# Performance work log

Hardware: AMD Instinct MI355X
Metric: run time of the kernel (lower is better)

Reference implementation:

```python
import math
import jax, jax.numpy as jnp
from jax import lax

D_MODEL = 2048
BATCH = 2
SEQ = 4096
DEPTH = 2

GRID_W = 64
CTX_LEN = 256
D_FF = 5504
N_MOD = 9
CHUNK = 128
A_WIDTH = 1024
A_GROUPS = 8
A_GROUP_DIM = A_WIDTH // A_GROUPS
B_WIDTH = 1024
B_HEAD_DIM = 64
B_HEADS = B_WIDTH // B_HEAD_DIM
DECAY_LORA = 96
ICL_LORA = 96
GATE_LORA = 256
C_HEADS = 8
C_HEAD_DIM = 64
C_WIDTH = C_HEADS * 2 * C_HEAD_DIM
BRANCH_W = 1024
N_BRANCH = 3
PROJ_SIZES = (A_WIDTH, A_WIDTH, 3 * B_WIDTH, GATE_LORA, 2 * DECAY_LORA, 2 * ICL_LORA, 3 * C_WIDTH, N_BRANCH * D_MODEL)
PROJ_W = sum(PROJ_SIZES)
ROPE_BASE = 10000.0
ROPE_AXIS_DIM = C_HEAD_DIM // 2
Q_BLOCK = 128
NORM_EPS = 1e-6
LN_X_EPS = 64e-5


def rms_norm(x, g, eps=NORM_EPS):
    x32 = x.astype(jnp.float32)
    y = x32 * lax.rsqrt(jnp.mean(x32 * x32, axis=-1, keepdims=True) + eps)
    return (y * g.astype(jnp.float32)).astype(x.dtype)


def modulate(h, shift, scale):
    return h * (1 + scale) + shift


def swiglu(h, w_in, w_out):
    gate, up = jnp.split(h @ w_in, 2, axis=-1)
    return (jax.nn.silu(gate) * up) @ w_out


def split_proj(p):
    out, start = [], 0
    for n in PROJ_SIZES:
        out.append(p[..., start:start + n])
        start += n
    return out


def conv3_centered(x, w):
    xp = jnp.pad(x, ((0, 0), (1, 1), (0, 0)))
    return xp[:, :-2] * w[0] + xp[:, 1:-1] * w[1] + xp[:, 2:] * w[2]


def rope_tables(n_tokens, dtype):
    rows = n_tokens // GRID_W
    row = jnp.repeat(jnp.arange(rows), GRID_W).astype(jnp.float32)
    col = jnp.tile(jnp.arange(GRID_W), rows).astype(jnp.float32)
    inv = 1.0 / (ROPE_BASE ** (jnp.arange(0, ROPE_AXIS_DIM, 2, dtype=jnp.float32) / ROPE_AXIS_DIM))
    ar, ac = row[:, None] * inv, col[:, None] * inv
    return tuple(t[:, None, None, :].astype(dtype) for t in (jnp.cos(ar), jnp.sin(ar), jnp.cos(ac), jnp.sin(ac)))


def _rotate(x, cos, sin):
    x1, x2 = jnp.split(x, 2, axis=-1)
    return jnp.concatenate([x1 * cos - x2 * sin, x2 * cos + x1 * sin], axis=-1)


def rope_2d(x, tabs):
    cr, sr, cc, sc = tabs
    return jnp.concatenate([_rotate(x[..., :ROPE_AXIS_DIM], cr, sr), _rotate(x[..., ROPE_AXIS_DIM:], cc, sc)], axis=-1)


def gmlp_branch(pu, pv, v_norm, ws, bs):
    bn, t, _ = pu.shape
    u = jax.nn.gelu(pu)
    v = rms_norm(jax.nn.gelu(pv).reshape(bn, t, A_GROUPS, A_GROUP_DIM), v_norm.reshape(A_GROUPS, A_GROUP_DIM))
    v = v.reshape(bn, t // CHUNK, CHUNK, A_GROUPS, A_GROUP_DIM)
    sv = jnp.einsum('gpq,bnqgc->bnpgc', ws, v) + bs.T[:, :, None]
    return u * sv.reshape(bn, t, A_WIDTH)


def rwkv_prep(p_rkv, p_w, p_a, conv_w, w0, w_up, a0, a_up, k_k, k_a):
    r, k, v = jnp.split(conv3_centered(p_rkv, conv_w), 3, axis=-1)
    bn, t, _ = r.shape
    f32 = jnp.float32
    heads = lambda z: z.astype(f32).reshape(z.shape[:-1] + (B_HEADS, B_HEAD_DIM))
    w_lo = w0 + jnp.einsum('btdr,drc->btdc', jnp.tanh(p_w.reshape(bn, t, 2, DECAY_LORA)), w_up)
    decay = jnp.exp(-jnp.exp(-jax.nn.softplus(-w_lo.astype(f32)) - 0.5))
    a = jax.nn.sigmoid((a0 + jnp.einsum('btdr,drc->btdc', p_a.reshape(bn, t, 2, ICL_LORA), a_up)).astype(f32))
    kk = heads(k * k_k)
    kk = kk * lax.rsqrt(jnp.sum(kk * kk, axis=-1, keepdims=True) + 1e-12)
    k_dir = k.astype(f32)[:, :, None, :] * (1 + (a - 1) * k_a.astype(f32))
    return (heads(r), heads(k_dir), heads(v), kk, heads(decay), heads(a))


def wkv7_scan(s0, decay, k, v, kk, a, r, reverse):
    seqs = (decay, k, v, kk, kk * a) + ((r,) if r is not None else ())
    xs = tuple(jnp.moveaxis(z, 1, 0) for z in seqs)

    def step(s, inp):
        w_t, k_t, v_t, kk_t, b_t = inp[:5]
        sa = jnp.einsum('bhvk,bhk->bhv', s, kk_t)
        s = s * w_t[:, :, None, :] - sa[..., None] * b_t[:, :, None, :] + v_t[..., None] * k_t[:, :, None, :]
        if r is None:
            return s, None
        return s, jnp.einsum('bhvk,bhk->bhv', s, inp[5])

    s, ys = lax.scan(step, s0, xs, reverse=reverse)
    return s, (None if r is None else jnp.moveaxis(ys, 0, 1))


def rwkv_bidirectional(prep_l, prep_c, ctx_out):
    r_l, kd_l, v_l, kk_l, dec_l, a_l = prep_l
    r_c, kd_c, v_c, kk_c, dec_c, a_c = prep_c
    s0 = jnp.zeros((r_l.shape[0], B_HEADS, B_HEAD_DIM, B_HEAD_DIM), jnp.float32)
    o_l, o_c = None, None
    for d in (0, 1):
        rev = d == 1
        s_c, yc_d = wkv7_scan(s0, dec_c[:, :, d], kd_c[:, :, d], v_c, kk_c, a_c[:, :, d], r_c if ctx_out else None, rev)
        _, yl_d = wkv7_scan(s_c, dec_l[:, :, d], kd_l[:, :, d], v_l, kk_l, a_l[:, :, d], r_l, rev)
        o_l = yl_d if o_l is None else o_l + yl_d
        if ctx_out:
            o_c = yc_d if o_c is None else o_c + yc_d
    return o_l, o_c


def rwkv_out(y, prep, p_g, g_up, ln_g, ln_b, r_k, out_dtype):
    r, k_dir, v = prep[0], prep[1], prep[2]
    mu = jnp.mean(y, axis=-1, keepdims=True)
    var = jnp.mean(jnp.square(y - mu), axis=-1, keepdims=True)
    y = (y - mu) * lax.rsqrt(var + LN_X_EPS) * ln_g.reshape(B_HEADS, B_HEAD_DIM) + ln_b.reshape(B_HEADS, B_HEAD_DIM)
    k_bar = 0.5 * (k_dir[:, :, 0] + k_dir[:, :, 1])
    y = y + jnp.sum(r * k_bar * r_k, axis=-1, keepdims=True) * v
    g = jax.nn.sigmoid(p_g) @ g_up
    bn, t = y.shape[:2]
    return y.reshape(bn, t, B_WIDTH).astype(out_dtype) * g


def diff_heads(p):
    q, k, v = jnp.split(p, 3, axis=-1)
    bn, t, _ = p.shape
    return (q.reshape(bn, t, C_HEADS, 2, C_HEAD_DIM), k.reshape(bn, t, C_HEADS, 2, C_HEAD_DIM),
            v.reshape(bn, t, C_HEADS, 2 * C_HEAD_DIM))


def diff_attn(q, k, v, lam):
    s = jnp.einsum('bqhjd,bkhjd->bhjqk', q, k).astype(jnp.float32) * (C_HEAD_DIM ** -0.5)
    p = jax.nn.softmax(s, axis=-1)
    attn = p[:, :, 0] - lam * p[:, :, 1]
    return jnp.einsum('bhqk,bkhe->bqhe', attn.astype(v.dtype), v)


def diff_post(o, subln, lam_init):
    return (rms_norm(o, subln) * (1.0 - lam_init)).reshape(o.shape[0], o.shape[1], C_WIDTH)


def gated_merge(ys, p_gate, b_gate, w_branch, w_out):
    gates = jnp.split(p_gate, N_BRANCH, axis=-1)
    z = jax.nn.sigmoid(gates[0] + b_gate[0]) * (ys[0] @ w_branch[0])
    for i in range(1, N_BRANCH):
        z = z + jax.nn.sigmoid(gates[i] + b_gate[i]) * (ys[i] @ w_branch[i])
    return z @ w_out


def token_mixer(h, hc, lp, lam_init, tabs, ctx_out):
    pl = split_proj(h @ lp['w_in'])
    pc = split_proj(hc @ lp['w_in'])
    ya = gmlp_branch(pl[0], pl[1], lp['gm_v_norm'], lp['gm_ws'], lp['gm_bs'])
    rw_args = (lp['rw_conv'], lp['rw_w0'], lp['rw_w_up'], lp['rw_a0'], lp['rw_a_up'], lp['rw_k_k'], lp['rw_k_a'])
    prep_l = rwkv_prep(pl[2], pl[4], pl[5], *rw_args)
    prep_c = rwkv_prep(pc[2], pc[4], pc[5], *rw_args)
    o_l, o_c = rwkv_bidirectional(prep_l, prep_c, ctx_out)
    out_args = (lp['rw_g_up'], lp['rw_ln_g'], lp['rw_ln_b'], lp['rw_r_k'])
    yb = rwkv_out(o_l, prep_l, pl[3], *out_args, h.dtype)
    lam_v = lp['da_lam'].astype(jnp.float32)
    lam = jnp.exp(jnp.sum(lam_v[0] * lam_v[1])) - jnp.exp(jnp.sum(lam_v[2] * lam_v[3])) + lam_init
    ql, kl, vl = diff_heads(pl[6])
    ql = rope_2d(rms_norm(ql, lp['da_q_norm']), tabs)
    kl = rope_2d(rms_norm(kl, lp['da_k_norm']), tabs)
    qc_raw, kc_raw, vc = diff_heads(pc[6])
    kc = rms_norm(kc_raw, lp['da_k_norm'])
    k_all = jnp.concatenate([kl, kc], axis=1)
    v_all = jnp.concatenate([vl, vc], axis=1)
    bn, t = h.shape[0], h.shape[1]
    nb = t // Q_BLOCK
    qb = jnp.moveaxis(ql.reshape(bn, nb, Q_BLOCK, C_HEADS, 2, C_HEAD_DIM), 1, 0)
    ob = lax.map(lambda qq: diff_attn(qq, k_all, v_all, lam), qb)
    o = jnp.moveaxis(ob, 0, 1).reshape(bn, t, C_HEADS, 2 * C_HEAD_DIM)
    yc = diff_post(o, lp['da_subln'], lam_init)
    y = gated_merge([ya, yb, yc], pl[7], lp['b_gate'], lp['w_branch'], lp['w_out'])
    if not ctx_out:
        return y, None
    ya_c = gmlp_branch(pc[0], pc[1], lp['gm_v_norm'], lp['gm_ws'], lp['gm_bs'])
    yb_c = rwkv_out(o_c, prep_c, pc[3], *out_args, hc.dtype)
    qc = rms_norm(qc_raw, lp['da_q_norm'])
    yc_c = diff_post(diff_attn(qc, kc, vc, lam), lp['da_subln'], lam_init)
    y_ctx = gated_merge([ya_c, yb_c, yc_c], pc[7], lp['b_gate'], lp['w_branch'], lp['w_out'])
    return y, y_ctx


def layer_forward(x, xc, mod, modc, lp, lam_init, tabs, last):
    ada = lambda m, j: m[..., j:j + 1, :]

    def half_ffn(z, m, i, w):
        hn = modulate(rms_norm(z, lp['norm_g'][i]), ada(m, 3 * i), ada(m, 3 * i + 1))
        return z + 0.5 * ada(m, 3 * i + 2) * swiglu(hn, lp['ffn_w_in'][w], lp['ffn_w_out'][w])

    x = half_ffn(x, mod, 0, 0)
    xc = half_ffn(xc, modc, 0, 0)
    h = modulate(rms_norm(x, lp['norm_g'][1]), ada(mod, 3), ada(mod, 4))
    hc = modulate(rms_norm(xc, lp['norm_g'][1]), ada(modc, 3), ada(modc, 4))
    y, yc = token_mixer(h, hc, lp, lam_init, tabs, ctx_out=not last)
    x = x + ada(mod, 5) * y
    x = half_ffn(x, mod, 2, 1)
    if not last:
        xc = xc + ada(modc, 5) * yc
        xc = half_ffn(xc, modc, 2, 1)
    return x, xc


def setup_inputs(seed: int = 0) -> dict:
    key = jax.random.key(seed)
    ks = jax.random.split(key, 32)
    nrm = lambda k, shape, s: jax.random.normal(k, shape, jnp.float32) * s
# ... rest of the reference not shown
```

## Files before the change

kernel.hip:

```cpp
#include <hip/hip_runtime.h>
#include <cstdio>
#include <cstdint>
namespace pg8 {
#define PG8_LAS __attribute__((address_space(3)))
typedef unsigned short bf16_t;
typedef short bf16x8 __attribute__((ext_vector_type(8)));
typedef float f32x4 __attribute__((ext_vector_type(4)));
typedef unsigned u32x4 __attribute__((ext_vector_type(4)));
constexpr int BM = 256, BK = 64, HALF = 128, HTB = HALF * BK * 2  , STAGE_BYTES = 8 * HTB, NXCD = 8, WGM = 8;

__host__ __device__ __forceinline__ int lds_byte(int r, int c) { const int st = (r >> 4) * 2 + (c >> 5), rr = r & 15, cc = c & 31, ob = rr * 64 + cc * 2; return st * 1024 + (ob ^ (((ob >> 9) & 1) << 5)); }
__host__ __device__ __forceinline__ void stage_rc(int b, int& R, int& C) { const int st = b / 1024, sb = b % 1024, swz = sb ^ (((sb >> 9) & 1) << 5); R = (st >> 1) * 16 + swz / 64; C = (st & 1) * 32 + (swz % 64) / 2; }
__host__ __device__ __forceinline__ int perm32(int rho) { const int n = rho >> 4, i = rho & 15; return 8 * (i >> 2) + 4 * n + (i & 3); }

struct Unit { int pm, pn, ks, kn, aux; };
struct Gemm { const bf16_t* A; const bf16_t* Bt; int M, N, K; };

struct StaticOrder {
    int nM, nN, nwg, G, c;
    __host__ __device__ void init(int M, int N, int G_, int c_) { nM = M / BM; nN = N / BM; nwg = nM * nN; G = G_; c = c_; }
    __host__ __device__ bool next(int i, Unit& u) const {
        const long L = (long)i * G + c; if (L >= nwg) return false;
        int wgid = (int)L; { const int q = nwg / NXCD, r = nwg % NXCD, xcd = wgid % NXCD, off = wgid / NXCD; wgid = (xcd < r ? xcd * (q + 1) : r * (q + 1) + (xcd - r) * q) + off; }
        const int nig = WGM * nN, gid = wgid / nig, fm = gid * WGM, gsz = (nM - fm) < WGM ? (nM - fm) : WGM;
// ... 511 lines not shown
            xb_add(&bar[XB_XGEN(b.x)], 1u);
            asm volatile("s_waitcnt vmcnt(0)" ::: "memory");
        } else {
            XB_SPIN(xb_ld(&bar[XB_XGEN(b.x)]) == gen, bar);
            __builtin_amdgcn_fence(__ATOMIC_ACQUIRE, "agent");
            asm volatile("s_waitcnt vmcnt(0)" ::: "memory");
        }
    }
    __syncthreads();
}

struct Args { const float* in[31]; float* out; unsigned char* ws; int ph_lo, ph_hi; };
enum In { I_X = 0, I_C, I_CTX, I_CCTX, I_WADA, I_BADA, I_NORMG, I_FFNIN, I_FFNOUT, I_WIN, I_GMVN, I_GMWS, I_GMBS, I_CONV, I_W0, I_WUP, I_A0, I_AUP, I_GUP, I_KK, I_KA, I_RK, I_LNG, I_LNB,
          I_QN, I_KN, I_LAM, I_SUBLN, I_WBR, I_BGATE, I_WOUT };

__device__ __forceinline__ void ph_ada(const Args& a, LAS unsigned char* lds, int tid, int vcu, int G) {
    LAS float* sc = (LAS float*)lds;
    LAS float* red = sc + 3 * 2048;
    const float* c = a.in[I_C]; const float* cc = a.in[I_CCTX];
    for (int i = tid; i < 3 * 2048; i += NTHR) { const float x = i < 4096 ? c[i] : cc[i - 4096]; sc[i] = x * fsigm(x); }
    __syncthreads();
    const int lane = tid & 63, wave = tid >> 6;
    float* mods = (float*)(a.ws + WS_MODS);
    for (int u = vcu; u < 576; u += G) {
        const int l = u / 288, jc = u % 288, j = jc * 64 + lane;
        const float* W = a.in[I_WADA] + (size_t)l * 2048 * 18432 + j;
        float s0 = 0.f, s1 = 0.f, s2 = 0.f;
        const int k0 = wave * 256;
#pragma unroll 8
        for (int k = 0; k < 256; ++k) { const float w = W[(size_t)(k0 + k) * 18432]; s0 += sc[k0 + k] * w; s1 += sc[2048 + k0 + k] * w; s2 += sc[4096 + k0 + k] * w; }
        red[(wave * 3 + 0) * 64 + lane] = s0; red[(wave * 3 + 1) * 64 + lane] = s1; red[(wave * 3 + 2) * 64 + lane] = s2;
        __syncthreads();
        if (wave < 3) { float s = a.in[I_BADA][(size_t)l * 18432 + j];
#pragma unroll
            for (int w8 = 0; w8 < 8; ++w8) s += red[(w8 * 3 + wave) * 64 + lane];
            mods[(size_t)(l * 3 + wave) * 18432 + j] = s; }
        __syncthreads();
    }
}
__device__ __forceinline__ void transpose_item(const float* W, int N, int sc0, bf16* WT, int Kd, int nd0, int k0, LAS float* scr, int lane, bool permq = false) {
// ... 2 lines not shown
        for (int i = 0; i < 32; ++i) { const int kk = 2 * i + (lane >> 5); scr[kk * 33 + (lane & 31)] = W[(size_t)(k0 + kk) * N + sc0 + (lane & 31)]; }
    } else {
#pragma unroll 8
        for (int i = 0; i < 32; ++i) { const int kk = 2 * i + (lane >> 5); scr[kk * 33 + (lane & 31)] = 0.f; }
    }
    asm volatile("s_waitcnt lgkmcnt(0)" ::: "memory");
    const int c = lane & 7;
#pragma unroll
    for (int j = 0; j < 4; ++j) { const int n = (lane >> 3) + 8 * j;
        const int ns = permq ? (((n & 7) < 4) ? 4 * (n >> 3) + (n & 7) : 16 + 4 * (n >> 3) + (n & 7) - 4) : n;
        const LAS float* s = scr + (8 * c) * 33 + ns;
        v4u o; o.x = pk2(s[0 * 33], s[1 * 33]); o.y = pk2(s[2 * 33], s[3 * 33]); o.z = pk2(s[4 * 33], s[5 * 33]); o.w = pk2(s[6 * 33], s[7 * 33]);
        *(GAS v4u*)(WT + (size_t)(nd0 + n) * Kd + k0 + 8 * c) = o; }
    asm volatile("s_waitcnt lgkmcnt(0)" ::: "memory");
}
__device__ __forceinline__ void ph_weights(const Args& a, LAS unsigned char* lds, int tid, int vcu, int G) {
    const int lane = tid & 63, wave = tid >> 6;
    LAS float* scr = (LAS float*)(lds + wave * 16384);
    const int gw = vcu * NWAVES + wave, NGW = G * NWAVES;
    constexpr int I_F1 = 32 * (FF2 / 32), I_F2 = (FF / 64) * (DM / 32), I_IN = 32 * (PROJP / 32), I_BR = 16 * (DM / 32), I_WO = 32 * (DM / 32);
    constexpr int NITEMS = 4 * I_F1 + 4 * I_F2 + 2 * I_IN + 6 * I_BR + 2 * I_WO;
    unsigned char* ws = a.ws;
    for (int it = gw; it < NITEMS; it += NGW) {
        int r = it;
        if (r < 4 * I_F1) { const int mi = r / I_F1, q = r % I_F1, nb = q % (FF2 / 32), kb = q / (FF2 / 32), nd0 = 32 * nb, pn = nd0 >> 8, rr = nd0 & 255;
            const int sc0 = rr < 128 ? pn * 128 + rr : FF + pn * 128 + (rr - 128);
            transpose_item(a.in[I_FFNIN] + (size_t)mi * DM * FF2, FF2, sc0, (bf16*)(ws + WS_WF1 + (size_t)mi * SZ_WF1), DM, nd0, 64 * kb, scr, lane); continue; }
        r -= 4 * I_F1;
        if (r < 4 * I_F2) { const int mi = r / I_F2, q = r % I_F2, nb = q % (DM / 32), kb = q / (DM / 32);
            transpose_item(a.in[I_FFNOUT] + (size_t)mi * FF * DM, DM, 32 * nb, (bf16*)(ws + WS_WF2 + (size_t)mi * SZ_WF2), FF, 32 * nb, 64 * kb, scr, lane); continue; }
        r -= 4 * I_F2;
        if (r < 2 * I_IN) { const int mi = r / I_IN, q = r % I_IN, nb = q % (PROJP / 32), kb = q / (PROJP / 32), nd0 = 32 * nb, T = nd0 >> 8, cc = nd0 & 255;
            int sc0; bool pq = false;
            if (T <= 21) sc0 = nd0;
            else if (T == 22) sc0 = cc < 128 ? nd0 : -1;
            else if (T <= 30) { sc0 = P_QKV + ((T - 23) * 4 + ((cc >> 5) & 3)) * 64 + (cc >> 7) * 32; pq = true; }
            else if (T <= 34) sc0 = P_QKV + 2048 + (nd0 - 31 * 256);
            else sc0 = P_GATE + (nd0 - 35 * 256);
            transpose_item(a.in[I_WIN] + (size_t)mi * DM * PROJ, PROJ, sc0, (bf16*)(ws + WS_WIN + (size_t)mi * SZ_WIN), DM, nd0, 64 * kb, scr, lane, pq); continue; }
        r -= 2 * I_IN;
        if (r < 6 * I_BR) { const int mi = r / I_BR, q = r % I_BR, nb = q % (DM / 32), kb = q / (DM / 32);
            transpose_item(a.in[I_WBR] + (size_t)mi * 1024 * DM, DM, 32 * nb, (bf16*)(ws + WS_WBR + (size_t)mi * ((size_t)DM * 1024 * 2)), 1024, 32 * nb, 64 * kb, scr, lane); continue; }
        r -= 6 * I_BR;
        { const int mi = r / I_WO, q = r % I_WO, nb = q % (DM / 32), kb = q / (DM / 32);
            transpose_item(a.in[I_WOUT] + (size_t)mi * DM * DM, DM, 32 * nb, (bf16*)(ws + WS_WOUT + (size_t)mi * SZ_WOUT), DM, 32 * nb, 64 * kb, scr, lane); }
    }
    const int gt = vcu * NTHR + tid, NGT = G * NTHR;
    for (int i = gt; i < NLAYER * LOW * (ACTW / 8); i += NGT) {
        const int l = i / (LOW * (ACTW / 8)), q = i % (LOW * (ACTW / 8)), n = q / (ACTW / 8), k0 = (q % (ACTW / 8)) * 8, sec = n >> 10, cc = n & 1023;
        float f[8];
#pragma unroll
        for (int e = 0; e < 8; ++e) { const int k = k0 + e; float v = 0.f;
            if (sec == 0) { if (k < 256) v = a.in[I_GUP][((size_t)l * 256 + k) * 1024 + cc]; }
            else if (sec <= 2) { const int d = sec - 1, kb = 256 + 128 * d; if (k >= kb && k < kb + 96) v = a.in[I_WUP][((size_t)(l * 2 + d) * 96 + (k - kb)) * 1024 + cc]; }
            else { const int d = sec - 3, kb = 512 + 128 * d; if (k >= kb && k < kb + 96) v = a.in[I_AUP][((size_t)(l * 2 + d) * 96 + (k - kb)) * 1024 + cc]; }
            f[e] = v; }
        *(GAS v4u*)((bf16*)(ws + WS_WLO) + ((size_t)l * LOW + n) * ACTW + k0) = pack8(f);
    }
    for (int i = gt; i < 64 * 16; i += NGT) { const int p = i >> 4, ii = i & 15;
        const float inv = exp2f(-(float)(2 * ii) * (1.f / 32.f) * 13.287712379549449f);
        const float rev = (float)p * inv * 0.15915494309189535f;
        float* rt = (float*)(ws + WS_ROPE) + 2 * i; rt[0] = __builtin_amdgcn_cosf(rev); rt[1] = __builtin_amdgcn_sinf(rev); }
}

__device__ __forceinline__ void ph_norm(const float* xl, const float* xc, const float* gain, const float* mods  , int si, bf16* XN, float* xs_out  , const float* part, int nsplit, int nrows, int gw, int NGW, int lane) {
    for (int m = gw; m < nrows; m += NGW) {
        const float* xr = m < NLAT ? xl + (size_t)m * DM : xc + (size_t)(m - NLAT) * DM;
        const int set = m < TSEQ ? 0 : (m < NLAT ? 1 : 2);
        const float* sh = mods + (size_t)(set * NMOD + si) * DM; const float* scl = sh + DM;
        f32x4 v[8]; float ss = 0.f;
#pragma unroll
        for (int j = 0; j < 8; ++j) v[j] = *(const GAS f32x4*)(xr + 4 * lane + 256 * j);
        if (m >= NLAT) {
            if (part != nullptr) for (int s = 0; s < nsplit; ++s) { const float* pr = part + ((size_t)s * NCTX + (m - NLAT)) * DM + 4 * lane;
#pragma unroll
                for (int j = 0; j < 8; ++j) v[j] = v[j] + *(const GAS f32x4*)(pr + 256 * j); }
#pragma unroll
            for (int j = 0; j < 8; ++j) *(GAS f32x4*)(xs_out + (size_t)m * DM + 4 * lane + 256 * j) = v[j];
        }
#pragma unroll
        for (int j = 0; j < 8; ++j) ss += (v[j].x * v[j].x + v[j].y * v[j].y) + (v[j].z * v[j].z + v[j].w * v[j].w);
        const float rinv = 1.f / sqrtf(wave_sum(ss) * (1.f / DM) + 1e-6f);
#pragma unroll
        for (int j = 0; j < 8; ++j) { const int col = 4 * lane + 256 * j;
            const f32x4 g = *(const GAS f32x4*)(gain + col), s1 = *(const GAS f32x4*)(scl + col), s0 = *(const GAS f32x4*)(sh + col);
            const f32x4 o = (v[j] * rinv * g) * (s1 + 1.f) + s0;
            v2u w; w.x = pk2(o.x, o.y); w.y = pk2(o.z, o.w);
            *(GAS v2u*)(XN + (size_t)m * DM + col) = w; }
    }
}

__device__ __forceinline__ void ph_e1(const Args& a, int l, int gt, int NGT) {
    unsigned char* ws = a.ws;
    const bf16* P = (const bf16*)(ws + WS_P);
    bf16* RK = (bf16*)(ws + WS_RKVK);
    const float* cw = a.in[I_CONV] + (size_t)l * 3 * 3072; const float* kkw = a.in[I_KK] + l * 1024;
    for (int i = gt; i < MT * 128; i += NGT) {
        const int m = i >> 7, c0 = (i & 127) * 8;
        const int t = m < NLAT ? (m & (TSEQ - 1)) : ((m - NLAT) & (TCTX - 1)), tl = m < NLAT ? TSEQ : TCTX;
        const bool hp = t > 0, hn = t < tl - 1;
        float rkv[3][8];
#pragma unroll
        for (int sec = 0; sec < 3; ++sec) {
            const int col = sec * 1024 + c0; const bf16* pc = P + (size_t)m * PROJP + P_RKV + col;
            float x0[8], x1[8], x2[8];
            unpack8(*(const GAS v4u*)pc, x1);
            if (hp) unpack8(*(const GAS v4u*)(pc - PROJP), x0);
            if (hn) unpack8(*(const GAS v4u*)(pc + PROJP), x2);
#pragma unroll
            for (int e = 0; e < 8; ++e) { float v = x1[e] * cw[3072 + col + e]; if (hp) v += x0[e] * cw[col + e]; if (hn) v += x2[e] * cw[2 * 3072 + col + e]; rkv[sec][e] = v; }
        }
        float kk8[8]; float ss = 0.f;
#pragma unroll
        for (int e = 0; e < 8; ++e) { kk8[e] = rkv[1][e] * kkw[c0 + e]; ss += kk8[e] * kk8[e]; }
        ss += __shfl_xor(ss, 1); ss += __shfl_xor(ss, 2); ss += __shfl_xor(ss, 4);
        const float rinv = 1.f / sqrtf(ss + 1e-12f);
        GAS v4u* dst = (GAS v4u*)(RK + (size_t)m * 4096 + c0 * 4);
#pragma unroll
        for (int j = 0; j < 4; ++j) { v4u o; o.x = pk2(rkv[0][2 * j], rkv[1][2 * j]); o.y = pk2(rkv[2][2 * j], kk8[2 * j] * rinv); o.z = pk2(rkv[0][2 * j + 1], rkv[1][2 * j + 1]); o.w = pk2(rkv[2][2 * j + 1], kk8[2 * j + 1] * rinv); dst[j] = o; }
    }
}

__device__ __forceinline__ void ph_gmlp(const Args& a, int l, LAS unsigned char* lds, int tid, int vcu, int G) {
    constexpr int VP = 136;
    LAS bf16* vnT = (LAS bf16*)lds;
    const bf16* P = (const bf16*)(a.ws + WS_P); bf16* YA = (bf16*)(a.ws + WS_Y3);
    const float* vng = a.in[I_GMVN] + l * 1024; const float* wsm = a.in[I_GMWS] + (size_t)l * 8 * 128 * 128; const float* bs = a.in[I_GMBS] + l * 8 * 128;
    const int lane = tid & 63, w = tid >> 6, fr = lane & 15, fq = lane >> 4;
    for (int u = vcu; u < (MT / 128) * 8; u += G) {
        const int n = u >> 3, g = u & 7, m0 = n * 128;
        { const int q = tid >> 2, qt = tid & 3; const bf16* src = P + (size_t)(m0 + q) * PROJP + P_V + g * 128 + qt * 32;
            float v[32]; float ss = 0.f;
#pragma unroll
            for (int j = 0; j < 4; ++j) { float f[8]; unpack8(*(const GAS v4u*)(src + 8 * j), f);
// ... 274 lines not shown
            if (blk > 0) { const LAS float* ypb = (const LAS float*)(lds + SC_Y) + ((blk - 1) & 1) * SC_BLK * 64;
                const int mp = scan_row((blk - 1) * SC_BLK, b, d), y0 = ((d * MT + mp) * 1024 + h * 64) * 4, ystep = (d ? -1 : 1) * 4096;
#pragma unroll
                for (int q = 0; q < 8; ++q) __builtin_amdgcn_raw_buffer_store_b32(__builtin_bit_cast(unsigned, ypb[(8 * hw + q) * 64 + lane]), YSr, lane * 4, y0 + (8 * hw + q) * ystep, 0); }
            if (blk + 1 < NBLK) scan_fill(LOr, RKr, kav, lds + ((blk + 1) & 1) * SC_BUF, blk + 1, b, h, d, hw, lane);
        }
        __syncthreads();
    }
    if (w >= 4) { const int hw = w - 4; const LAS float* ypb = (const LAS float*)(lds + SC_Y) + ((NBLK - 1) & 1) * SC_BLK * 64;
        const int mp = scan_row((NBLK - 1) * SC_BLK, b, d), y0 = ((d * MT + mp) * 1024 + h * 64) * 4, ystep = (d ? -1 : 1) * 4096;
#pragma unroll
        for (int q = 0; q < 8; ++q) __builtin_amdgcn_raw_buffer_store_b32(__builtin_bit_cast(unsigned, ypb[(8 * hw + q) * 64 + lane]), YSr, lane * 4, y0 + (8 * hw + q) * ystep, 0); }
    __syncthreads();
}

__device__ __forceinline__ void ph_rwkv_out(const Args& a, int l, int gt, int NGT) {
    const float* OJ = (const float*)(a.ws + WS_OJ); bf16* YC = (bf16*)(a.ws + WS_Y3) + (size_t)2 * MT * 1024;
    const float* subln = a.in[I_SUBLN] + l * 128;
    float lam, lam_init;
    { const int lane = threadIdx.x & 63; const float* lv = a.in[I_LAM] + l * 256;
      float l1 = lv[lane] * lv[64 + lane], l2 = lv[128 + lane] * lv[192 + lane]; l1 = wave_sum(l1); l2 = wave_sum(l2);
      lam_init = 0.8f - 0.6f * __expf(-0.3f * (float)l); lam = __expf(l1) - __expf(l2) + lam_init; }
    const float* LO = (const float*)(a.ws + WS_R1); const bf16* RK = (const bf16*)(a.ws + WS_RKVK); const float* YS = (const float*)(a.ws + WS_YS);
    bf16* YB = (bf16*)(a.ws + WS_Y3) + (size_t)MT * 1024;
    const float* ka = a.in[I_KA] + l * 1024; const float* rkw = a.in[I_RK] + l * 1024; const float* lng = a.in[I_LNG] + l * 1024; const float* lnb = a.in[I_LNB] + l * 1024;
    for (int i = gt; i < MT * 128; i += NGT) {
        const int m = i >> 7, c0 = (i & 127) * 8;
        float y[8]; float s1 = 0.f;
        { const f32x4 a0 = *(const GAS f32x4*)(YS + (size_t)m * 1024 + c0), a1 = *(const GAS f32x4*)(YS + (size_t)m * 1024 + c0 + 4),
                      b0 = *(const GAS f32x4*)(YS + ((size_t)MT + m) * 1024 + c0), b1 = *(const GAS f32x4*)(YS + ((size_t)MT + m) * 1024 + c0 + 4);
            y[0] = a0.x + b0.x; y[1] = a0.y + b0.y; y[2] = a0.z + b0.z; y[3] = a0.w + b0.w; y[4] = a1.x + b1.x; y[5] = a1.y + b1.y; y[6] = a1.z + b1.z; y[7] = a1.w + b1.w; }
#pragma unroll
        for (int e = 0; e < 8; ++e) s1 += y[e];
        s1 += __shfl_xor(s1, 1); s1 += __shfl_xor(s1, 2); s1 += __shfl_xor(s1, 4);
        const float mu = s1 * (1.f / 64.f); float s2 = 0.f;
#pragma unroll
        for (int e = 0; e < 8; ++e) { y[e] -= mu; s2 += y[e] * y[e]; }
        s2 += __shfl_xor(s2, 1); s2 += __shfl_xor(s2, 2); s2 += __shfl_xor(s2, 4);
        const float rstd = 1.f / sqrtf(s2 * (1.f / 64.f) + 64e-5f);
        float r[8], k[8], v[8];
        { const GAS v4u* rp = (const GAS v4u*)(RK + (size_t)m * 4096 + c0 * 4);
#pragma unroll
          for (int j = 0; j < 4; ++j) { const v4u q = rp[j]; r[2 * j] = bflo(q.x); k[2 * j] = bfhi(q.x); v[2 * j] = bflo(q.y); r[2 * j + 1] = bflo(q.z); k[2 * j + 1] = bfhi(q.z); v[2 * j + 1] = bflo(q.w); } }
        float rk = 0.f;
#pragma unroll
        for (int e = 0; e < 8; ++e) { const int c = c0 + e; const float am = 0.5f * (LO[(size_t)m * LOW + 3072 + c] + LO[(size_t)m * LOW + 4096 + c]);
            rk += r[e] * (k[e] * (1.f + (am - 1.f) * ka[c])) * rkw[c]; }
        rk += __shfl_xor(rk, 1); rk += __shfl_xor(rk, 2); rk += __shfl_xor(rk, 4);
        float o[8];
#pragma unroll
        for (int e = 0; e < 8; ++e) { const int c = c0 + e; o[e] = (y[e] * rstd * lng[c] + lnb[c] + rk * v[e]) * LO[(size_t)m * LOW + c]; }
        *(GAS v4u*)(YB + (size_t)m * 1024 + c0) = pack8(o);
        { const f32x4 p0 = *(const GAS f32x4*)(OJ + (size_t)m * 1024 + c0), p1 = *(const GAS f32x4*)(OJ + (size_t)m * 1024 + c0 + 4),
                      q0 = *(const GAS f32x4*)(OJ + ((size_t)MT + m) * 1024 + c0), q1 = *(const GAS f32x4*)(OJ + ((size_t)MT + m) * 1024 + c0 + 4);
          float d[8]; d[0] = p0.x - lam * q0.x; d[1] = p0.y - lam * q0.y; d[2] = p0.z - lam * q0.z; d[3] = p0.w - lam * q0.w; d[4] = p1.x - lam * q1.x; d[5] = p1.y - lam * q1.y; d[6] = p1.z - lam * q1.z; d[7] = p1.w - lam * q1.w;
          float ss = 0.f;
#pragma unroll
          for (int e = 0; e < 8; ++e) ss += d[e] * d[e];
          ss += __shfl_xor(ss, 1); ss += __shfl_xor(ss, 2); ss += __shfl_xor(ss, 4); ss += __shfl_xor(ss, 8);
          const float rinv = (1.f - lam_init) / sqrtf(ss * (1.f / 128.f) + 1e-6f);
#pragma unroll
          for (int e = 0; e < 8; ++e) d[e] = d[e] * rinv * subln[(c0 & 127) + e];
          *(GAS v4u*)(YC + (size_t)m * 1024 + c0) = pack8(d); }
    }
}

constexpr int PH_PER_LAYER = 13, NPH = 1 + NLAYER * PH_PER_LAYER;
#define IN(k) (lo <= (k) && (k) < hi)
#define SEAM(k) do { if (IN(k) && IN((k) + 1)) xcd_barrier(bar); } while (0)
#ifndef ONLY_PH
// ... 27 lines not shown
        if (INL(3)) REPL(3) ph_norm(XS, XS + (size_t)NLAT * DM, normg + DM, mods, 3, (bf16*)XN, XS, PART, 16, MT, gw, NGW, lane);
        SEAML(3);
        if (INL(4)) REPL(4) { pg8::Gemm g{XN, (const pg8::bf16_t*)(ws + WS_WIN + (size_t)l * SZ_WIN), MT, PROJP, DM}; pg8::StaticOrder S; S.init(MT, PROJP, G, bx);
            pg8::EpiProj E{(pg8::bf16_t*)(ws + WS_P), PROJP, (pg8::bf16_t*)(ws + WS_ACT), (pg8::bf16_t*)(ws + WS_QK), args.in[I_QN] + l * 64, args.in[I_KN] + l * 64, (const float*)(ws + WS_ROPE), NLAT, TSEQ};
            pg8::gemm_phase<pg8::EpiProj, pg8::StaticOrder, true, true>(lds, g, S, E); }
        SEAML(4);
        if (INL(5)) REPL(5) { pg8::Gemm g{(const pg8::bf16_t*)(ws + WS_ACT), (const pg8::bf16_t*)(ws + WS_WLO + (size_t)l * SZ_WLO), MT, LOW, ACTW}; pg8::LoraOrder S; S.init(MT, LOW, G, bx);
            pg8::EpiLora E{(float*)(ws + WS_R1), args.in[I_W0] + l * 2048, args.in[I_A0] + l * 2048}; pg8::gemm_phase<pg8::EpiLora, pg8::LoraOrder, true, true>(lds, g, S, E);
            ph_e1(args, l, gt, NGT); }
        SEAML(5);
        if (INL(6)) REPL(6) {
            if (bx < 64) scan_unit(args, l, bx, lds, tid);
            else { ph_attn(args, !last, (char*)lds_raw, bx - 64, G - 64); __syncthreads(); ph_gmlp(args, l, lds, tid, bx - 64, G - 64); }
        }
        SEAML(6);
        if (INL(7)) REPL(7) ph_rwkv_out(args, l, gt, NGT);
        SEAML(7);
        if (INL(8)) REPL(8) { pg8::Gemm g{(const pg8::bf16_t*)(ws + WS_Y3), (const pg8::bf16_t*)(ws + WS_WBR + (size_t)l * SZ_WBR), 3 * MT, 3 * DM, 1024}; pg8::MergeOrder S{G, bx, MT / 256, last ? NLAT / 256 : MT / 256};
            pg8::EpiMerge E{(const pg8::bf16_t*)(ws + WS_P) + P_GATE2, PROJP, args.in[I_BGATE] + (size_t)l * 3 * DM, (float*)(ws + WS_YS), XN, MT / 256};
            pg8::gemm_phase<pg8::EpiMerge, pg8::MergeOrder, true, true>(lds, g, S, E); }
        SEAML(8);
        if (INL(9)) REPL(9) { pg8::Gemm g{XN, (const pg8::bf16_t*)(ws + WS_WOUT + (size_t)l * SZ_WOUT), MT, DM, DM}; pg8::SplitCtxOrder S{G, vcu, NLAT / 256, last ? 0 : NCTX / 256, 8, DM / 64};
            pg8::EpiResid E{XS, 0L, XS, 0L, mods + 5 * DM, NMOD * DM, 1.0f, NLAT / 256, TSEQ / 256, PART, NCTX};
            pg8::gemm_phase<pg8::EpiResid, pg8::SplitCtxOrder, true, true>(lds, g, S, E); }
        SEAML(9);
        if (INL(10)) REPL(10) ph_norm(XS, XS + (size_t)NLAT * DM, normg + 2 * DM, mods, 6, (bf16*)XN, XS, PART, 8, last ? NLAT : MT, gw, NGW, lane);
        SEAML(10);
        if (INL(11)) REPL(11) { pg8::Gemm g{XN, (const pg8::bf16_t*)(ws + WS_WF1 + (size_t)(l * 2 + 1) * SZ_WF1), MT, FF2, DM}; pg8::StaticOrder S; S.init(last ? NLAT : MT, FF2, G, bx);
            pg8::EpiSwiglu E{Hb, FF}; pg8::gemm_phase<pg8::EpiSwiglu, pg8::StaticOrder, true, true>(lds, g, S, E); }
        SEAML(11);
        if (INL(12)) REPL(12) { pg8::Gemm g{Hb, (const pg8::bf16_t*)(ws + WS_WF2 + (size_t)(l * 2 + 1) * SZ_WF2), MT, DM, FF}; pg8::SplitCtxOrder S{G, vcu, NLAT / 256, last ? 0 : NCTX / 256, 16, FF / 64};
// ... 4 lines not shown
__global__ void __launch_bounds__(NTHR, 2) fwd(Args args) {
    extern __shared__ __attribute__((aligned(16))) unsigned char lds_raw[];
    LAS unsigned char* lds = (LAS unsigned char*)lds_raw;
    const int tid = threadIdx.x, lane = tid & 63, wave = __builtin_amdgcn_readfirstlane(tid >> 6);
    const int G = gridDim.x; const int bx = blockIdx.x; const int vcu = (G % 8 == 0) ? (bx % 8) * (G / 8) + bx / 8 : bx;
    const int gw = vcu * NWAVES + wave, NGW = G * NWAVES, gt = vcu * NTHR + tid, NGT = G * NTHR;
    unsigned char* ws = args.ws;
    volatile LAS unsigned* MISC = (volatile LAS unsigned*)(lds + MISC_OFF);
    for (int u = tid; u < (LDS_BYTES - LDSCTL_OFF) / 4; u += NTHR) ((LAS unsigned*)(lds + LDSCTL_OFF))[u] = 0u;
    __syncthreads();
    const int lo = args.ph_lo, hi = args.ph_hi;
    const bool multi = (hi - lo) > 1;
    XcdBarrier bar; bar.bar = (unsigned*)(ws + WS_CTL) + CW_BAR; bar.x = 0; bar.st = nullptr;
    if (multi) bar = xcd_barrier_post((unsigned*)(ws + WS_CTL) + CW_BAR, MISC + 8);

    if ((ONLY_PH < 0 || ONLY_PH == 100) && IN(0)) REPL(16) { ph_ada(args, lds, tid, vcu, G); __syncthreads(); ph_weights(args, lds, tid, vcu, G); }
    SEAM(0);

    layer_body<0>(args, lds, lds_raw, ws, bar, lo, hi, tid, lane, G, bx, vcu, gw, NGW, gt, NGT);
    layer_body<1>(args, lds, lds_raw, ws, bar, lo, hi, tid, lane, G, bx, vcu, gw, NGW, gt, NGT);
#undef IN
#undef SEAM
}

#ifndef MK_PER_PHASE
#define MK_PER_PHASE 0
#endif
extern "C" void kernel_launch(void* const* d_in, const int* in_sizes, int n_in, void* d_out, int out_size, void* d_ws, size_t ws_size, hipStream_t stream) {
    static int grid = 0;
    if (grid == 0) {
        if (n_in != 31 || in_sizes[0] != NLAT * DM || out_size != NLAT * DM || ws_size < WS_END) {
// ... 20 lines not shown
```

Measured before the change: 5.854 ms.

## Batch loads for ILP in norm, conv and rwkv-out; split setup per layer

Several independent changes. The RMS-norm and conv/normalize phases now process two items per iteration and issue all their loads before computing, to get more loads in flight. The context-row norm uses one wave in four and sums split partials two at a time. The rwkv-out phase hoists all global loads to the loop top and skips context rows in the last layer. The setup phase now runs the ada projection and weight transposes per layer, with the small-table init split into its own function. The extra live vectors raise register pressure, which may reduce occupancy.

```diff
diff --git a/kernel.hip b/kernel.hip
--- a/kernel.hip
+++ b/kernel.hip
@@ -549,7 +549,7 @@
 enum In { I_X = 0, I_C, I_CTX, I_CCTX, I_WADA, I_BADA, I_NORMG, I_FFNIN, I_FFNOUT, I_WIN, I_GMVN, I_GMWS, I_GMBS, I_CONV, I_W0, I_WUP, I_A0, I_AUP, I_GUP, I_KK, I_KA, I_RK, I_LNG, I_LNB,
           I_QN, I_KN, I_LAM, I_SUBLN, I_WBR, I_BGATE, I_WOUT };
 
-__device__ __forceinline__ void ph_ada(const Args& a, LAS unsigned char* lds, int tid, int vcu, int G) {
+__device__ __forceinline__ void ph_ada(const Args& a, int l, LAS unsigned char* lds, int tid, int vcu, int G) {
     LAS float* sc = (LAS float*)lds;
     LAS float* red = sc + 3 * 2048;
     const float* c = a.in[I_C]; const float* cc = a.in[I_CCTX];
@@ -557,8 +557,8 @@
     __syncthreads();
     const int lane = tid & 63, wave = tid >> 6;
     float* mods = (float*)(a.ws + WS_MODS);
-    for (int u = vcu; u < 576; u += G) {
-        const int l = u / 288, jc = u % 288, j = jc * 64 + lane;
+    for (int u = vcu; u < 288; u += G) {
+        const int jc = u, j = jc * 64 + lane;
         const float* W = a.in[I_WADA] + (size_t)l * 2048 * 18432 + j;
         float s0 = 0.f, s1 = 0.f, s2 = 0.f;
         const int k0 = wave * 256;
@@ -591,23 +591,23 @@
         *(GAS v4u*)(WT + (size_t)(nd0 + n) * Kd + k0 + 8 * c) = o; }
     asm volatile("s_waitcnt lgkmcnt(0)" ::: "memory");
 }
-__device__ __forceinline__ void ph_weights(const Args& a, LAS unsigned char* lds, int tid, int vcu, int G) {
+__device__ __forceinline__ void ph_weights(const Args& a, int l, LAS unsigned char* lds, int tid, int vcu, int G) {
     const int lane = tid & 63, wave = tid >> 6;
     LAS float* scr = (LAS float*)(lds + wave * 16384);
     const int gw = vcu * NWAVES + wave, NGW = G * NWAVES;
     constexpr int I_F1 = 32 * (FF2 / 32), I_F2 = (FF / 64) * (DM / 32), I_IN = 32 * (PROJP / 32), I_BR = 16 * (DM / 32), I_WO = 32 * (DM / 32);
-    constexpr int NITEMS = 4 * I_F1 + 4 * I_F2 + 2 * I_IN + 6 * I_BR + 2 * I_WO;
+    constexpr int NITEMS = 2 * I_F1 + 2 * I_F2 + I_IN + 3 * I_BR + I_WO;
     unsigned char* ws = a.ws;
     for (int it = gw; it < NITEMS; it += NGW) {
         int r = it;
-        if (r < 4 * I_F1) { const int mi = r / I_F1, q = r % I_F1, nb = q % (FF2 / 32), kb = q / (FF2 / 32), nd0 = 32 * nb, pn = nd0 >> 8, rr = nd0 & 255;
+        if (r < 2 * I_F1) { const int mi = l * 2 + r / I_F1, q = r % I_F1, nb = q % (FF2 / 32), kb = q / (FF2 / 32), nd0 = 32 * nb, pn = nd0 >> 8, rr = nd0 & 255;
             const int sc0 = rr < 128 ? pn * 128 + rr : FF + pn * 128 + (rr - 128);
             transpose_item(a.in[I_FFNIN] + (size_t)mi * DM * FF2, FF2, sc0, (bf16*)(ws + WS_WF1 + (size_t)mi * SZ_WF1), DM, nd0, 64 * kb, scr, lane); continue; }
-        r -= 4 * I_F1;
-        if (r < 4 * I_F2) { const int mi = r / I_F2, q = r % I_F2, nb = q % (DM / 32), kb = q / (DM / 32);
+        r -= 2 * I_F1;
+        if (r < 2 * I_F2) { const int mi = l * 2 + r / I_F2, q = r % I_F2, nb = q % (DM / 32), kb = q / (DM / 32);
             transpose_item(a.in[I_FFNOUT] + (size_t)mi * FF * DM, DM, 32 * nb, (bf16*)(ws + WS_WF2 + (size_t)mi * SZ_WF2), FF, 32 * nb, 64 * kb, scr, lane); continue; }
-        r -= 4 * I_F2;
-        if (r < 2 * I_IN) { const int mi = r / I_IN, q = r % I_IN, nb = q % (PROJP / 32), kb = q / (PROJP / 32), nd0 = 32 * nb, T = nd0 >> 8, cc = nd0 & 255;
+        r -= 2 * I_F2;
+        if (r < I_IN) { const int mi = l, q = r, nb = q % (PROJP / 32), kb = q / (PROJP / 32), nd0 = 32 * nb, T = nd0 >> 8, cc = nd0 & 255;
             int sc0; bool pq = false;
             if (T <= 21) sc0 = nd0;
             else if (T == 22) sc0 = cc < 128 ? nd0 : -1;
@@ -615,13 +615,16 @@
             else if (T <= 34) sc0 = P_QKV + 2048 + (nd0 - 31 * 256);
             else sc0 = P_GATE + (nd0 - 35 * 256);
             transpose_item(a.in[I_WIN] + (size_t)mi * DM * PROJ, PROJ, sc0, (bf16*)(ws + WS_WIN + (size_t)mi * SZ_WIN), DM, nd0, 64 * kb, scr, lane, pq); continue; }
-        r -= 2 * I_IN;
-        if (r < 6 * I_BR) { const int mi = r / I_BR, q = r % I_BR, nb = q % (DM / 32), kb = q / (DM / 32);
+        r -= I_IN;
+        if (r < 3 * I_BR) { const int mi = l * 3 + r / I_BR, q = r % I_BR, nb = q % (DM / 32), kb = q / (DM / 32);
             transpose_item(a.in[I_WBR] + (size_t)mi * 1024 * DM, DM, 32 * nb, (bf16*)(ws + WS_WBR + (size_t)mi * ((size_t)DM * 1024 * 2)), 1024, 32 * nb, 64 * kb, scr, lane); continue; }
-        r -= 6 * I_BR;
-        { const int mi = r / I_WO, q = r % I_WO, nb = q % (DM / 32), kb = q / (DM / 32);
+        r -= 3 * I_BR;
+        { const int mi = l, q = r, nb = q % (DM / 32), kb = q / (DM / 32);
             transpose_item(a.in[I_WOUT] + (size_t)mi * DM * DM, DM, 32 * nb, (bf16*)(ws + WS_WOUT + (size_t)mi * SZ_WOUT), DM, 32 * nb, 64 * kb, scr, lane); }
     }
+}
+__device__ __forceinline__ void ph_small(const Args& a, int tid, int vcu, int G) {
+    unsigned char* ws = a.ws;
     const int gt = vcu * NTHR + tid, NGT = G * NTHR;
     for (int i = gt; i < NLAYER * LOW * (ACTW / 8); i += NGT) {
         const int l = i / (LOW * (ACTW / 8)), q = i % (LOW * (ACTW / 8)), n = q / (ACTW / 8), k0 = (q % (ACTW / 8)) * 8, sec = n >> 10, cc = n & 1023;
@@ -640,61 +643,90 @@
         float* rt = (float*)(ws + WS_ROPE) + 2 * i; rt[0] = __builtin_amdgcn_cosf(rev); rt[1] = __builtin_amdgcn_sinf(rev); }
 }
 
-__device__ __forceinline__ void ph_norm(const float* xl, const float* xc, const float* gain, const float* mods  , int si, bf16* XN, float* xs_out  , const float* part, int nsplit, int nrows, int gw, int NGW, int lane) {
-    for (int m = gw; m < nrows; m += NGW) {
-        const float* xr = m < NLAT ? xl + (size_t)m * DM : xc + (size_t)(m - NLAT) * DM;
-        const int set = m < TSEQ ? 0 : (m < NLAT ? 1 : 2);
-        const float* sh = mods + (size_t)(set * NMOD + si) * DM; const float* scl = sh + DM;
-        f32x4 v[8]; float ss = 0.f;
-#pragma unroll
-        for (int j = 0; j < 8; ++j) v[j] = *(const GAS f32x4*)(xr + 4 * lane + 256 * j);
-        if (m >= NLAT) {
-            if (part != nullptr) for (int s = 0; s < nsplit; ++s) { const float* pr = part + ((size_t)s * NCTX + (m - NLAT)) * DM + 4 * lane;
-#pragma unroll
-                for (int j = 0; j < 8; ++j) v[j] = v[j] + *(const GAS f32x4*)(pr + 256 * j); }
-#pragma unroll
-            for (int j = 0; j < 8; ++j) *(GAS f32x4*)(xs_out + (size_t)m * DM + 4 * lane + 256 * j) = v[j];
-        }
-#pragma unroll
-        for (int j = 0; j < 8; ++j) ss += (v[j].x * v[j].x + v[j].y * v[j].y) + (v[j].z * v[j].z + v[j].w * v[j].w);
-        const float rinv = 1.f / sqrtf(wave_sum(ss) * (1.f / DM) + 1e-6f);
-#pragma unroll
-        for (int j = 0; j < 8; ++j) { const int col = 4 * lane + 256 * j;
-            const f32x4 g = *(const GAS f32x4*)(gain + col), s1 = *(const GAS f32x4*)(scl + col), s0 = *(const GAS f32x4*)(sh + col);
-            const f32x4 o = (v[j] * rinv * g) * (s1 + 1.f) + s0;
-            v2u w; w.x = pk2(o.x, o.y); w.y = pk2(o.z, o.w);
-            *(GAS v2u*)(XN + (size_t)m * DM + col) = w; }
-    }
-}
-
+__device__ __forceinline__ void norm_row_store(f32x4 (&v)[8], int m, const float* gain, const float* mods, int si, bf16* XN, int lane) {
+    float ss = 0.f;
+#pragma unroll
+    for (int j = 0; j < 8; ++j) ss += (v[j].x * v[j].x + v[j].y * v[j].y) + (v[j].z * v[j].z + v[j].w * v[j].w);
+    const float rinv = 1.f / sqrtf(wave_sum(ss) * (1.f / DM) + 1e-6f);
+    const int set = m < TSEQ ? 0 : (m < NLAT ? 1 : 2);
+    const float* sh = mods + (size_t)(set * NMOD + si) * DM; const float* scl = sh + DM;
+#pragma unroll
+    for (int j = 0; j < 8; ++j) { const int col = 4 * lane + 256 * j;
+        const f32x4 g = *(const GAS f32x4*)(gain + col), s1 = *(const GAS f32x4*)(scl + col), s0 = *(const GAS f32x4*)(sh + col);
+        const f32x4 o = (v[j] * rinv * g) * (s1 + 1.f) + s0;
+        v2u w; w.x = pk2(o.x, o.y); w.y = pk2(o.z, o.w);
+        *(GAS v2u*)(XN + (size_t)m * DM + col) = w; }
+}
+__device__ __forceinline__ void ph_norm(const float* xl, const float* xc, const float* gain, const float* mods  , int si, bf16* XN, float* xs_out, const float* part, int nsplit, int nrows, int gw, int NGW, int lane) {
+    for (int m = gw; m < NLAT; m += 2 * NGW) {
+        const int m2 = m + NGW; const bool two = m2 < NLAT;
+        f32x4 v[8], u[8];
+#pragma unroll
+        for (int j = 0; j < 8; ++j) v[j] = *(const GAS f32x4*)(xl + (size_t)m * DM + 4 * lane + 256 * j);
+        if (two) {
+#pragma unroll
+            for (int j = 0; j < 8; ++j) u[j] = *(const GAS f32x4*)(xl + (size_t)m2 * DM + 4 * lane + 256 * j); }
+        norm_row_store(v, m, gain, mods, si, XN, lane);
+        if (two) norm_row_store(u, m2, gain, mods, si, XN, lane);
+    }
+    if (nrows > NLAT && (gw & 3) == 0) for (int r = gw >> 2; r < NCTX; r += NGW >> 2) {
+        const int m = NLAT + r;
+        f32x4 v[8];
+#pragma unroll
+        for (int j = 0; j < 8; ++j) v[j] = *(const GAS f32x4*)(xc + (size_t)r * DM + 4 * lane + 256 * j);
+        if (part != nullptr)
+#pragma nounroll
+        for (int s = 0; s < nsplit; s += 2) {
+            f32x4 p[2][8];
+#pragma unroll
+            for (int q = 0; q < 2; ++q)
+#pragma unroll
+                for (int j = 0; j < 8; ++j) p[q][j] = *(const GAS f32x4*)(part + ((size_t)(s + q) * NCTX + r) * DM + 4 * lane + 256 * j);
+#pragma unroll
+            for (int q = 0; q < 2; ++q)
+#pragma unroll
+                for (int j = 0; j < 8; ++j) v[j] = v[j] + p[q][j]; }
+#pragma unroll
+        for (int j = 0; j < 8; ++j) *(GAS f32x4*)(xs_out + (size_t)m * DM + 4 * lane + 256 * j) = v[j];
+        norm_row_store(v, m, gain, mods, si, XN, lane);
+    }
+}
+
+struct RkvkItem { v4u x[3][3]; int m, c0; bool hp, hn; };
+__device__ __forceinline__ void rkvk_load(RkvkItem& it, const bf16* P, int i) {
+    const int m = i >> 7, c0 = (i & 127) * 8; it.m = m; it.c0 = c0;
+    const int t = m < NLAT ? (m & (TSEQ - 1)) : ((m - NLAT) & (TCTX - 1)), tl = m < NLAT ? TSEQ : TCTX;
+    it.hp = t > 0; it.hn = t < tl - 1;
+#pragma unroll
+    for (int sec = 0; sec < 3; ++sec) { const bf16* pc = P + (size_t)m * PROJP + P_RKV + sec * 1024 + c0;
+        it.x[sec][1] = *(const GAS v4u*)pc;
+        it.x[sec][0] = it.hp ? *(const GAS v4u*)(pc - PROJP) : (v4u){0u, 0u, 0u, 0u};
+        it.x[sec][2] = it.hn ? *(const GAS v4u*)(pc + PROJP) : (v4u){0u, 0u, 0u, 0u}; }
+}
+__device__ __forceinline__ void rkvk_finish(const RkvkItem& it, bf16* RK, const float* cw, const float* kkw) {
+    const int c0 = it.c0; float rkv[3][8];
+#pragma unroll
+    for (int sec = 0; sec < 3; ++sec) { const int col = sec * 1024 + c0; float x0[8], x1[8], x2[8];
+        unpack8(it.x[sec][0], x0); unpack8(it.x[sec][1], x1); unpack8(it.x[sec][2], x2);
+#pragma unroll
+        for (int e = 0; e < 8; ++e) rkv[sec][e] = x1[e] * cw[3072 + col + e] + x0[e] * cw[col + e] + x2[e] * cw[2 * 3072 + col + e]; }
+    float kk8[8]; float ss = 0.f;
+#pragma unroll
+    for (int e = 0; e < 8; ++e) { kk8[e] = rkv[1][e] * kkw[c0 + e]; ss += kk8[e] * kk8[e]; }
+    ss += __shfl_xor(ss, 1); ss += __shfl_xor(ss, 2); ss += __shfl_xor(ss, 4);
+    const float rinv = 1.f / sqrtf(ss + 1e-12f);
+    GAS v4u* dst = (GAS v4u*)(RK + (size_t)it.m * 4096 + c0 * 4);
+#pragma unroll
+    for (int j = 0; j < 4; ++j) { v4u o; o.x = pk2(rkv[0][2 * j], rkv[1][2 * j]); o.y = pk2(rkv[2][2 * j], kk8[2 * j] * rinv); o.z = pk2(rkv[0][2 * j + 1], rkv[1][2 * j + 1]); o.w = pk2(rkv[2][2 * j + 1], kk8[2 * j + 1] * rinv); dst[j] = o; }
+}
 __device__ __forceinline__ void ph_e1(const Args& a, int l, int gt, int NGT) {
-    unsigned char* ws = a.ws;
-    const bf16* P = (const bf16*)(ws + WS_P);
-    bf16* RK = (bf16*)(ws + WS_RKVK);
+    const bf16* P = (const bf16*)(a.ws + WS_P); bf16* RK = (bf16*)(a.ws + WS_RKVK);
     const float* cw = a.in[I_CONV] + (size_t)l * 3 * 3072; const float* kkw = a.in[I_KK] + l * 1024;
-    for (int i = gt; i < MT * 128; i += NGT) {
-        const int m = i >> 7, c0 = (i & 127) * 8;
-        const int t = m < NLAT ? (m & (TSEQ - 1)) : ((m - NLAT) & (TCTX - 1)), tl = m < NLAT ? TSEQ : TCTX;
-        const bool hp = t > 0, hn = t < tl - 1;
-        float rkv[3][8];
-#pragma unroll
-        for (int sec = 0; sec < 3; ++sec) {
-            const int col = sec * 1024 + c0; const bf16* pc = P + (size_t)m * PROJP + P_RKV + col;
-            float x0[8], x1[8], x2[8];
-            unpack8(*(const GAS v4u*)pc, x1);
-            if (hp) unpack8(*(const GAS v4u*)(pc - PROJP), x0);
-            if (hn) unpack8(*(const GAS v4u*)(pc + PROJP), x2);
-#pragma unroll
-            for (int e = 0; e < 8; ++e) { float v = x1[e] * cw[3072 + col + e]; if (hp) v += x0[e] * cw[col + e]; if (hn) v += x2[e] * cw[2 * 3072 + col + e]; rkv[sec][e] = v; }
-        }
-        float kk8[8]; float ss = 0.f;
-#pragma unroll
-        for (int e = 0; e < 8; ++e) { kk8[e] = rkv[1][e] * kkw[c0 + e]; ss += kk8[e] * kk8[e]; }
-        ss += __shfl_xor(ss, 1); ss += __shfl_xor(ss, 2); ss += __shfl_xor(ss, 4);
-        const float rinv = 1.f / sqrtf(ss + 1e-12f);
-        GAS v4u* dst = (GAS v4u*)(RK + (size_t)m * 4096 + c0 * 4);
-#pragma unroll
-        for (int j = 0; j < 4; ++j) { v4u o; o.x = pk2(rkv[0][2 * j], rkv[1][2 * j]); o.y = pk2(rkv[2][2 * j], kk8[2 * j] * rinv); o.z = pk2(rkv[0][2 * j + 1], rkv[1][2 * j + 1]); o.w = pk2(rkv[2][2 * j + 1], kk8[2 * j + 1] * rinv); dst[j] = o; }
+    constexpr int NI = MT * 128;
+    for (int i = gt; i < NI; i += 2 * NGT) {
+        RkvkItem A, B; const bool two = i + NGT < NI;
+        rkvk_load(A, P, i); if (two) rkvk_load(B, P, i + NGT);
+        rkvk_finish(A, RK, cw, kkw); if (two) rkvk_finish(B, RK, cw, kkw);
     }
 }
 
@@ -999,7 +1031,7 @@
     __syncthreads();
 }
 
-__device__ __forceinline__ void ph_rwkv_out(const Args& a, int l, int gt, int NGT) {
+__device__ __forceinline__ void ph_rwkv_out(const Args& a, int l, int nrows, int gt, int NGT) {
     const float* OJ = (const float*)(a.ws + WS_OJ); bf16* YC = (bf16*)(a.ws + WS_Y3) + (size_t)2 * MT * 1024;
     const float* subln = a.in[I_SUBLN] + l * 128;
     float lam, lam_init;
@@ -1009,12 +1041,18 @@
     const float* LO = (const float*)(a.ws + WS_R1); const bf16* RK = (const bf16*)(a.ws + WS_RKVK); const float* YS = (const float*)(a.ws + WS_YS);
     bf16* YB = (bf16*)(a.ws + WS_Y3) + (size_t)MT * 1024;
     const float* ka = a.in[I_KA] + l * 1024; const float* rkw = a.in[I_RK] + l * 1024; const float* lng = a.in[I_LNG] + l * 1024; const float* lnb = a.in[I_LNB] + l * 1024;
-    for (int i = gt; i < MT * 128; i += NGT) {
+    for (int i = gt; i < nrows * 128; i += NGT) {
         const int m = i >> 7, c0 = (i & 127) * 8;
+        const f32x4 ya0 = *(const GAS f32x4*)(YS + (size_t)m * 1024 + c0), ya1 = *(const GAS f32x4*)(YS + (size_t)m * 1024 + c0 + 4),
+                    yb0 = *(const GAS f32x4*)(YS + ((size_t)MT + m) * 1024 + c0), yb1 = *(const GAS f32x4*)(YS + ((size_t)MT + m) * 1024 + c0 + 4);
+        const GAS v4u* rp = (const GAS v4u*)(RK + (size_t)m * 4096 + c0 * 4);
+        const v4u q0 = rp[0], q1 = rp[1], q2 = rp[2], q3 = rp[3];
+        const float* lo = LO + (size_t)m * LOW + c0;
+        const f32x4 g0 = *(const GAS f32x4*)lo, g1 = *(const GAS f32x4*)(lo + 4), aa0 = *(const GAS f32x4*)(lo + 3072), aa1 = *(const GAS f32x4*)(lo + 3076), ab0 = *(const GAS f32x4*)(lo + 4096), ab1 = *(const GAS f32x4*)(lo + 4100);
+        const f32x4 p0 = *(const GAS f32x4*)(OJ + (size_t)m * 1024 + c0), p1 = *(const GAS f32x4*)(OJ + (size_t)m * 1024 + c0 + 4),
+                    o0 = *(const GAS f32x4*)(OJ + ((size_t)MT + m) * 1024 + c0), o1 = *(const GAS f32x4*)(OJ + ((size_t)MT + m) * 1024 + c0 + 4);
         float y[8]; float s1 = 0.f;
-        { const f32x4 a0 = *(const GAS f32x4*)(YS + (size_t)m * 1024 + c0), a1 = *(const GAS f32x4*)(YS + (size_t)m * 1024 + c0 + 4),
-                      b0 = *(const GAS f32x4*)(YS + ((size_t)MT + m) * 1024 + c0), b1 = *(const GAS f32x4*)(YS + ((size_t)MT + m) * 1024 + c0 + 4);
-            y[0] = a0.x + b0.x; y[1] = a0.y + b0.y; y[2] = a0.z + b0.z; y[3] = a0.w + b0.w; y[4] = a1.x + b1.x; y[5] = a1.y + b1.y; y[6] = a1.z + b1.z; y[7] = a1.w + b1.w; }
+        y[0] = ya0.x + yb0.x; y[1] = ya0.y + yb0.y; y[2] = ya0.z + yb0.z; y[3] = ya0.w + yb0.w; y[4] = ya1.x + yb1.x; y[5] = ya1.y + yb1.y; y[6] = ya1.z + yb1.z; y[7] = ya1.w + yb1.w;
 #pragma unroll
         for (int e = 0; e < 8; ++e) s1 += y[e];
         s1 += __shfl_xor(s1, 1); s1 += __shfl_xor(s1, 2); s1 += __shfl_xor(s1, 4);
@@ -1024,21 +1062,21 @@
         s2 += __shfl_xor(s2, 1); s2 += __shfl_xor(s2, 2); s2 += __shfl_xor(s2, 4);
         const float rstd = 1.f / sqrtf(s2 * (1.f / 64.f) + 64e-5f);
         float r[8], k[8], v[8];
-        { const GAS v4u* rp = (const GAS v4u*)(RK + (size_t)m * 4096 + c0 * 4);
-#pragma unroll
-          for (int j = 0; j < 4; ++j) { const v4u q = rp[j]; r[2 * j] = bflo(q.x); k[2 * j] = bfhi(q.x); v[2 * j] = bflo(q.y); r[2 * j + 1] = bflo(q.z); k[2 * j + 1] = bfhi(q.z); v[2 * j + 1] = bflo(q.w); } }
+        r[0] = bflo(q0.x); k[0] = bfhi(q0.x); v[0] = bflo(q0.y); r[1] = bflo(q0.z); k[1] = bfhi(q0.z); v[1] = bflo(q0.w);
+        r[2] = bflo(q1.x); k[2] = bfhi(q1.x); v[2] = bflo(q1.y); r[3] = bflo(q1.z); k[3] = bfhi(q1.z); v[3] = bflo(q1.w);
+        r[4] = bflo(q2.x); k[4] = bfhi(q2.x); v[4] = bflo(q2.y); r[5] = bflo(q2.z); k[5] = bfhi(q2.z); v[5] = bflo(q2.w);
+        r[6] = bflo(q3.x); k[6] = bfhi(q3.x); v[6] = bflo(q3.y); r[7] = bflo(q3.z); k[7] = bfhi(q3.z); v[7] = bflo(q3.w);
+        const float am[8] = {0.5f * (aa0.x + ab0.x), 0.5f * (aa0.y + ab0.y), 0.5f * (aa0.z + ab0.z), 0.5f * (aa0.w + ab0.w), 0.5f * (aa1.x + ab1.x), 0.5f * (aa1.y + ab1.y), 0.5f * (aa1.z + ab1.z), 0.5f * (aa1.w + ab1.w)};
+        const float gv[8] = {g0.x, g0.y, g0.z, g0.w, g1.x, g1.y, g1.z, g1.w};
         float rk = 0.f;
 #pragma unroll
-        for (int e = 0; e < 8; ++e) { const int c = c0 + e; const float am = 0.5f * (LO[(size_t)m * LOW + 3072 + c] + LO[(size_t)m * LOW + 4096 + c]);
-            rk += r[e] * (k[e] * (1.f + (am - 1.f) * ka[c])) * rkw[c]; }
+        for (int e = 0; e < 8; ++e) { const int c = c0 + e; rk += r[e] * (k[e] * (1.f + (am[e] - 1.f) * ka[c])) * rkw[c]; }
         rk += __shfl_xor(rk, 1); rk += __shfl_xor(rk, 2); rk += __shfl_xor(rk, 4);
         float o[8];
 #pragma unroll
-        for (int e = 0; e < 8; ++e) { const int c = c0 + e; o[e] = (y[e] * rstd * lng[c] + lnb[c] + rk * v[e]) * LO[(size_t)m * LOW + c]; }
+        for (int e = 0; e < 8; ++e) { const int c = c0 + e; o[e] = (y[e] * rstd * lng[c] + lnb[c] + rk * v[e]) * gv[e]; }
         *(GAS v4u*)(YB + (size_t)m * 1024 + c0) = pack8(o);
-        { const f32x4 p0 = *(const GAS f32x4*)(OJ + (size_t)m * 1024 + c0), p1 = *(const GAS f32x4*)(OJ + (size_t)m * 1024 + c0 + 4),
-                      q0 = *(const GAS f32x4*)(OJ + ((size_t)MT + m) * 1024 + c0), q1 = *(const GAS f32x4*)(OJ + ((size_t)MT + m) * 1024 + c0 + 4);
-          float d[8]; d[0] = p0.x - lam * q0.x; d[1] = p0.y - lam * q0.y; d[2] = p0.z - lam * q0.z; d[3] = p0.w - lam * q0.w; d[4] = p1.x - lam * q1.x; d[5] = p1.y - lam * q1.y; d[6] = p1.z - lam * q1.z; d[7] = p1.w - lam * q1.w;
+        { float d[8]; d[0] = p0.x - lam * o0.x; d[1] = p0.y - lam * o0.y; d[2] = p0.z - lam * o0.z; d[3] = p0.w - lam * o0.w; d[4] = p1.x - lam * o1.x; d[5] = p1.y - lam * o1.y; d[6] = p1.z - lam * o1.z; d[7] = p1.w - lam * o1.w;
           float ss = 0.f;
 #pragma unroll
           for (int e = 0; e < 8; ++e) ss += d[e] * d[e];
@@ -1096,7 +1134,7 @@
             else { ph_attn(args, !last, (char*)lds_raw, bx - 64, G - 64); __syncthreads(); ph_gmlp(args, l, lds, tid, bx - 64, G - 64); }
         }
         SEAML(6);
-        if (INL(7)) REPL(7) ph_rwkv_out(args, l, gt, NGT);
+        if (INL(7)) REPL(7) ph_rwkv_out(args, l, last ? NLAT : MT, gt, NGT);
         SEAML(7);
         if (INL(8)) REPL(8) { pg8::Gemm g{(const pg8::bf16_t*)(ws + WS_Y3), (const pg8::bf16_t*)(ws + WS_WBR + (size_t)l * SZ_WBR), 3 * MT, 3 * DM, 1024}; pg8::MergeOrder S{G, bx, MT / 256, last ? NLAT / 256 : MT / 256};
             pg8::EpiMerge E{(const pg8::bf16_t*)(ws + WS_P) + P_GATE2, PROJP, args.in[I_BGATE] + (size_t)l * 3 * DM, (float*)(ws + WS_YS), XN, MT / 256};
@@ -1131,7 +1169,8 @@
     XcdBarrier bar; bar.bar = (unsigned*)(ws + WS_CTL) + CW_BAR; bar.x = 0; bar.st = nullptr;
     if (multi) bar = xcd_barrier_post((unsigned*)(ws + WS_CTL) + CW_BAR, MISC + 8);
 
-    if ((ONLY_PH < 0 || ONLY_PH == 100) && IN(0)) REPL(16) { ph_ada(args, lds, tid, vcu, G); __syncthreads(); ph_weights(args, lds, tid, vcu, G); }
+    if ((ONLY_PH < 0 || ONLY_PH == 100) && IN(0)) REPL(16) {
+        ph_ada(args, 0, lds, tid, vcu, G); __syncthreads(); ph_ada(args, 1, lds, tid, vcu, G); __syncthreads(); ph_weights(args, 0, lds, tid, vcu, G); ph_weights(args, 1, lds, tid, vcu, G); ph_small(args, tid, vcu, G); }
     SEAM(0);
 
     layer_body<0>(args, lds, lds_raw, ws, bar, lo, hi, tid, lane, G, bx, vcu, gw, NGW, gt, NGT);
```

Result: faster. 5.636 ms (-3.7%).
